# Optimization experiments

Hardware: AMD Instinct MI355X
Metric: run time of the kernel (lower is better)

## Reference

```python
"""Hybrid bidirectional encoder trunk: DEPTH layers, each = adaLN-modulated pre-RMSNorm parallel-mixer sub-layer
(differential attention with rotary || bidirectional S5 diagonal state space + GLU, merged by per-channel sigmoid gates,
one output projection) followed by an adaLN-modulated pre-RMSNorm ConvFFN sub-layer; final RMSNorm.

Inputs:  x (BATCH, SEQ, D_MODEL) float32, c (BATCH, D_MODEL) float32 conditioning vector, plus per-layer parameters
         stacked along a leading DEPTH axis.
Output:  (BATCH, SEQ, D_MODEL)
"""
import math
import jax, jax.numpy as jnp
from jax import lax

D_MODEL = 1024
BATCH = 8
SEQ = 4096
DEPTH = 2

N_HEADS = 8
HEAD_DIM = 64
ROPE_THETA = 10000.0
Q_BLOCK = 128
SSM_WIDTH = 512
SSM_GROUP = 16
SSM_GROUPS = SSM_WIDTH // SSM_GROUP
SSM_STATE = 64
DT_MIN = 1e-3
DT_MAX = 1e-1
D_FF = 2816
CONV_WIDTH = 3
EPS = 1e-6
SUBLN_EPS = 1e-5

QK_WIDTH = 2 * N_HEADS * HEAD_DIM
V_WIDTH = N_HEADS * 2 * HEAD_DIM
SPLIT_IDX = [QK_WIDTH, 2 * QK_WIDTH, 2 * QK_WIDTH + V_WIDTH,
             2 * QK_WIDTH + V_WIDTH + SSM_WIDTH, 2 * QK_WIDTH + V_WIDTH + SSM_WIDTH + D_MODEL]
IN_WIDTH = 2 * QK_WIDTH + V_WIDTH + SSM_WIDTH + 2 * D_MODEL


def rmsnorm(x, w, eps=EPS):
    xf = x.astype(jnp.float32)
    y = xf * lax.rsqrt(jnp.mean(xf * xf, axis=-1, keepdims=True) + eps)
    return (y * w.astype(jnp.float32)).astype(x.dtype)


def rope_tables(seq):
    half = HEAD_DIM // 2
    inv_freq = ROPE_THETA ** (-jnp.arange(0, half, dtype=jnp.float32) / half)
    ang = jnp.arange(seq, dtype=jnp.float32)[:, None] * inv_freq[None, :]
    return jnp.cos(ang)[:, None, :], jnp.sin(ang)[:, None, :]


def apply_rope(x, cos, sin):
    half = HEAD_DIM // 2
    x1, x2 = x[..., :half], x[..., half:]
    out = jnp.concatenate([x1 * cos - x2 * sin, x2 * cos + x1 * sin], axis=-1)
    return out.astype(x.dtype)


def diff_attention(q, k, v, lam, sub_w, lambda_init):
    B, S = q.shape[0], q.shape[1]
    nb = S // Q_BLOCK
    scale = 1.0 / math.sqrt(HEAD_DIM)
    qb = q.reshape(B, nb, Q_BLOCK, 2 * N_HEADS, HEAD_DIM).transpose(1, 0, 2, 3, 4)

    def attend_block(qblk):
        s = jnp.einsum('bqhd,bkhd->bhqk', qblk, k).astype(jnp.float32) * scale
        p = jax.nn.softmax(s, axis=-1).reshape(B, N_HEADS, 2, Q_BLOCK, S)
        a = p[:, :, 0] - lam * p[:, :, 1]
        return jnp.einsum('bhqk,bkhe->bqhe', a.astype(v.dtype), v)

    o = lax.map(attend_block, qb)
    o = o.transpose(1, 0, 2, 3, 4).reshape(B, S, N_HEADS, 2 * HEAD_DIM)
    o = rmsnorm(o, sub_w, SUBLN_EPS) * (1.0 - lambda_init)
    return o.reshape(B, S, V_WIDTH)


def s5_direction(u, lam_re, lam_im, log_dt, b_re, b_im, c_re, c_im, reverse):
    S = u.shape[0]
    lam_re = lam_re.astype(jnp.float32)
    lam_im = lam_im.astype(jnp.float32)
    dt = jnp.exp(log_dt.astype(jnp.float32))[:, None]
    mag = jnp.exp(lam_re * dt)
    ang = lam_im * dt
    abar_re = mag * jnp.cos(ang)
    abar_im = mag * jnp.sin(ang)
    den = lam_re * lam_re + lam_im * lam_im
    nr = abar_re - 1.0
    ni = abar_im
    f_re = (nr * lam_re + ni * lam_im) / den
    f_im = (ni * lam_re - nr * lam_im) / den
    b_re = b_re.astype(jnp.float32)
    b_im = b_im.astype(jnp.float32)
    bb_re = f_re[..., None] * b_re - f_im[..., None] * b_im
    bb_im = f_re[..., None] * b_im + f_im[..., None] * b_re
    bu_re = jnp.einsum('sbgn,gpn->sbgp', u, bb_re)
    bu_im = jnp.einsum('sbgn,gpn->sbgp', u, bb_im)
    G, P = abar_re.shape
    a_re = jnp.broadcast_to(abar_re[None, None], (S, 1, G, P))
    a_im = jnp.broadcast_to(abar_im[None, None], (S, 1, G, P))

    def combine(e1, e2):
        a1r, a1i, b1r, b1i = e1
        a2r, a2i, b2r, b2i = e2
        return (a2r * a1r - a2i * a1i,
                a2r * a1i + a2i * a1r,
                a2r * b1r - a2i * b1i + b2r,
                a2r * b1i + a2i * b1r + b2i)

    _, _, xr, xi = lax.associative_scan(combine, (a_re, a_im, bu_re, bu_im), axis=0, reverse=reverse)
    return (jnp.einsum('sbgp,gnp->sbgn', xr, c_re.astype(jnp.float32))
            - jnp.einsum('sbgp,gnp->sbgn', xi, c_im.astype(jnp.float32)))


def bidirectional_s5(u, lam_re, lam_im, log_dt, b_re, b_im, c_re, c_im, d_skip):
    B, S, _ = u.shape
    us = u.astype(jnp.float32).transpose(1, 0, 2).reshape(S, B, SSM_GROUPS, SSM_GROUP)
    y_fwd = s5_direction(us, lam_re[0], lam_im[0], log_dt[0], b_re[0], b_im[0], c_re[0], c_im[0], False)
    y_bwd = s5_direction(us, lam_re[1], lam_im[1], log_dt[1], b_re[1], b_im[1], c_re[1], c_im[1], True)
    y = y_fwd + y_bwd + d_skip.astype(jnp.float32).reshape(SSM_GROUPS, SSM_GROUP) * us
    return y.reshape(S, B, SSM_WIDTH).transpose(1, 0, 2).astype(u.dtype)


def depthwise_conv_centred(x, w, b):
    xp = jnp.pad(x, ((0, 0), (1, 1), (0, 0)))
    return xp[:, :-2] * w[0] + xp[:, 1:-1] * w[1] + xp[:, 2:] * w[2] + b


def setup_inputs(seed: int = 0) -> dict:
    key = jax.random.key(seed)
    ks = jax.random.split(key, 32)
    f32 = jnp.float32
    L, G, P, N = DEPTH, SSM_GROUPS, SSM_STATE, SSM_GROUP

    def nrm(k, shape, scale):
        return jax.random.normal(k, shape, f32) * scale

    n_idx = jnp.arange(P, dtype=f32)
    lam_re = -0.5 + 0.01 * jax.random.normal(ks[14], (L, 2, G, P), f32)
    lam_im = math.pi * n_idx + 0.01 * jax.random.normal(ks[15], (L, 2, G, P), f32)
    log_dt = jax.random.uniform(ks[16], (L, 2, G), f32, math.log(DT_MIN), math.log(DT_MAX))
    inv_sqrt2 = 1.0 / math.sqrt(2.0)

    return {
        "x": nrm(ks[0], (BATCH, SEQ, D_MODEL), 1.0),
        "c": nrm(ks[1], (BATCH, D_MODEL), 1.0),
        "norm1_w": 1.0 + nrm(ks[2], (L, D_MODEL), 0.01),
        "norm2_w": 1.0 + nrm(ks[3], (L, D_MODEL), 0.01),
        "ada_w": nrm(ks[4], (L, D_MODEL, 6 * D_MODEL), D_MODEL ** -0.5),
        "ada_b": nrm(ks[5], (L, 6 * D_MODEL), 0.01),
        "w_in": nrm(ks[6], (L, D_MODEL, IN_WIDTH), D_MODEL ** -0.5),
        "lam_q1": nrm(ks[7], (L, HEAD_DIM), 0.1),
        "lam_k1": nrm(ks[8], (L, HEAD_DIM), 0.1),
        "lam_q2": nrm(ks[9], (L, HEAD_DIM), 0.1),
        "lam_k2": nrm(ks[10], (L, HEAD_DIM), 0.1),
        "subln_w": 1.0 + nrm(ks[11], (L, 2 * HEAD_DIM), 0.01),
        "w_attn_out": nrm(ks[12], (L, V_WIDTH, D_MODEL), V_WIDTH ** -0.5),
        "ssm_lam_re": lam_re,
        "ssm_lam_im": lam_im,
        "ssm_log_dt": log_dt,
        "ssm_b_re": nrm(ks[17], (L, 2, G, P, N), N ** -0.5 * inv_sqrt2),
        "ssm_b_im": nrm(ks[18], (L, 2, G, P, N), N ** -0.5 * inv_sqrt2),
        "ssm_c_re": nrm(ks[19], (L, 2, G, N, P), P ** -0.5 * inv_sqrt2),
        "ssm_c_im": nrm(ks[20], (L, 2, G, N, P), P ** -0.5 * inv_sqrt2),
        "ssm_d": nrm(ks[21], (L, SSM_WIDTH), 1.0),
        "w_glu_a": nrm(ks[22], (L, SSM_WIDTH, D_MODEL), SSM_WIDTH ** -0.5),
        "w_glu_b": nrm(ks[23], (L, SSM_WIDTH, D_MODEL), SSM_WIDTH ** -0.5),
        "w_out": nrm(ks[24], (L, D_MODEL, D_MODEL), D_MODEL ** -0.5),
        "w_up": nrm(ks[25], (L, D_MODEL, 2 * D_FF), D_MODEL ** -0.5),
        "conv_w": nrm(ks[26], (L, CONV_WIDTH, 2 * D_FF), CONV_WIDTH ** -0.5),
        "conv_b": nrm(ks[27], (L, 2 * D_FF), 0.01),
        "w_down": nrm(ks[28], (L, D_FF, D_MODEL), D_FF ** -0.5),
        "final_w": 1.0 + nrm(ks[29], (D_MODEL,), 0.01),
    }


def reference(x, c, norm1_w, norm2_w, ada_w, ada_b, w_in, lam_q1, lam_k1, lam_q2, lam_k2, subln_w,
              w_attn_out, ssm_lam_re, ssm_lam_im, ssm_log_dt, ssm_b_re, ssm_b_im, ssm_c_re, ssm_c_im,
              ssm_d, w_glu_a, w_glu_b, w_out, w_up, conv_w, conv_b, w_down, final_w):
    B, S, _ = x.shape
    cos, sin = rope_tables(S)
    c_act = jax.nn.silu(c)
    for l in range(DEPTH):
        lambda_init = 0.8 - 0.6 * math.exp(-0.3 * l)
        mod = c_act @ ada_w[l] + ada_b[l]
        shift1, scale1, gate1, shift2, scale2, gate2 = [m[:, None, :] for m in jnp.split(mod, 6, axis=-1)]

        h = rmsnorm(x, norm1_w[l]) * (1.0 + scale1) + shift1
        proj = h @ w_in[l]
        q, k, v, u, g_attn, g_ssm = jnp.split(proj, SPLIT_IDX, axis=-1)

        q = apply_rope(q.reshape(B, S, 2 * N_HEADS, HEAD_DIM), cos, sin)
        k = apply_rope(k.reshape(B, S, 2 * N_HEADS, HEAD_DIM), cos, sin)
        v = v.reshape(B, S, N_HEADS, 2 * HEAD_DIM)
        lam = (jnp.exp(jnp.sum(lam_q1[l] * lam_k1[l]).astype(jnp.float32))
               - jnp.exp(jnp.sum(lam_q2[l] * lam_k2[l]).astype(jnp.float32)) + lambda_init)
        o_attn = diff_attention(q, k, v, lam, subln_w[l], lambda_init) @ w_attn_out[l]

        y = bidirectional_s5(u, ssm_lam_re[l], ssm_lam_im[l], ssm_log_dt[l], ssm_b_re[l], ssm_b_im[l],
                             ssm_c_re[l], ssm_c_im[l], ssm_d[l])
        y = jax.nn.gelu(y)
        o_ssm = (y @ w_glu_a[l]) * jax.nn.sigmoid(y @ w_glu_b[l])

        merged = jax.nn.sigmoid(g_attn) * o_attn + jax.nn.sigmoid(g_ssm) * o_ssm
        x = x + gate1 * (merged @ w_out[l])

        h = rmsnorm(x, norm2_w[l]) * (1.0 + scale2) + shift2
        up = depthwise_conv_centred(h @ w_up[l], conv_w[l], conv_b[l])
        val, gt = jnp.split(up, 2, axis=-1)
        x = x + gate2 * ((jax.nn.silu(gt) * val) @ w_down[l])
    return rmsnorm(x, final_w)
```

## Files before the change

### kernel.hip

```cpp
#include <hip/hip_runtime.h>
#include <hip/hip_cooperative_groups.h>
#include <cstdio>
#include <cstdint>
namespace cg = cooperative_groups;

#define LAS __attribute__((address_space(3)))
typedef unsigned short bf16_t;
typedef short bf16x8 __attribute__((ext_vector_type(8)));
typedef short s16x4 __attribute__((ext_vector_type(4)));
typedef float f32x2 __attribute__((ext_vector_type(2)));
typedef float f32x4 __attribute__((ext_vector_type(4)));
typedef float f32x16 __attribute__((ext_vector_type(16)));
typedef unsigned u32x2 __attribute__((ext_vector_type(2)));
typedef unsigned u32x4 __attribute__((ext_vector_type(4)));

constexpr int NB = 8, SEQ = 4096, DM = 1024, T = NB * SEQ, DFF = 2816, NUP = 2 * DFF, NWAVES = 8, NTHR = 512;
constexpr int CH = 32, NCH = SEQ / CH, KX = 768;
constexpr size_t MiB = 1u << 20;
constexpr size_t WS_MOD = 1 * MiB, WS_ROPE = 2 * MiB, WS_PW = 3 * MiB, WS_BB = 5 * MiB, WS_KM = 6 * MiB;
constexpr size_t WS_WQKVU = 8 * MiB, WS_WG = 15 * MiB, WS_WAO = 19 * MiB, WS_WGLU = 21 * MiB, WS_WOUT = 23 * MiB, WS_WUP = 25 * MiB, WS_WDOWN = 36 * MiB;
constexpr size_t WS_TMAT = 42 * MiB, WS_EMAT = 66 * MiB, WS_XN = 74 * MiB;
constexpr size_t WS_Q = 138 * MiB, WS_K = 202 * MiB, WS_V = 266 * MiB, WS_UEXT = 330 * MiB, WS_XLOC = 378 * MiB, WS_SCR = 410 * MiB;
constexpr size_t WS_UP = 138 * MiB, WS_ACT = 314 * MiB, WS_END = 490 * MiB;
constexpr int LDS_BYTES = 147456;
// ... 230 lines not shown
#define PK4(P, BASE, OUT) do { unsigned a0 = cvt_pk_bf16(P[BASE + 0], P[BASE + 1]), a1 = cvt_pk_bf16(P[BASE + 2], P[BASE + 3]);   \
    unsigned b0 = cvt_pk_bf16(P[BASE + 4], P[BASE + 5]), b1 = cvt_pk_bf16(P[BASE + 6], P[BASE + 7]);                              \
    auto r0 = __builtin_amdgcn_permlane32_swap(a0, b0, false, false); auto r1 = __builtin_amdgcn_permlane32_swap(a1, b1, false, false); \
    u32x4 w = {r0[0], r1[0], r0[1], r1[1]}; OUT = *reinterpret_cast<bf16x8*>(&w); } while (0)
    PK4(p0, 0, pa0); PK4(p0, 8, pa1); PK4(p1, 0, pa2); PK4(p1, 8, pa3);
#undef PK4
}
__device__ __forceinline__ void qkt(f32x16& p0, f32x16& p1, const char* Ks, const bf16x8* qr, int r32, int hi) {
    p0 = f32x16{}; p1 = f32x16{};
#pragma unroll
    for (int d0 = 0; d0 < 4; ++d0) { const int cb = (d0 * 16 + hi * 8) * 2;
        const bf16x8 b0 = *reinterpret_cast<const bf16x8*>(Ks + KSWZ(r32, cb));
        const bf16x8 b1 = *reinterpret_cast<const bf16x8*>(Ks + KSWZ(32 + r32, cb));
        p0 = __builtin_amdgcn_mfma_f32_32x32x16_bf16(b0, qr[d0], p0, 0, 0, 0);
        p1 = __builtin_amdgcn_mfma_f32_32x32x16_bf16(b1, qr[d0], p1, 0, 0, 0); }
}
__device__ __forceinline__ int v_st(int k, int c) { const int kk = (k & ~0xC) | ((k & 4) << 1) | ((k & 8) >> 1); return ((kk >> 3) * 4 + (c >> 5)) * 512 + ((kk & 7) * 32 + (c & 31)) * 2; }
__device__ __forceinline__ int v_rd_base(int lane) { return ((lane & 3) << 3) | (((lane >> 2) & 3) << 6) | (((lane >> 4) & 1) << 5) | (((lane >> 5) & 1) << 8); }
constexpr int v_rd_off(int d0, int ks, int half) { return d0 * 512 + ks * 4096 + half * 2048; }
template <int OFF> __device__ __forceinline__ s16x4 tr_read(int vb) {
    s16x4 r; asm volatile("ds_read_b64_tr_b16 %0, %1 offset:%2" : "=&v"(r) : "v"(vb), "i"(OFF) : "memory"); return r;
}
template <int D0> __device__ __forceinline__ void pv_one(f32x16& od, int vb, bf16x8 pa0, bf16x8 pa1, bf16x8 pa2, bf16x8 pa3) {
    const s16x4 l0 = tr_read<v_rd_off(D0, 0, 0)>(vb), h0 = tr_read<v_rd_off(D0, 0, 1)>(vb), l1 = tr_read<v_rd_off(D0, 1, 0)>(vb), h1 = tr_read<v_rd_off(D0, 1, 1)>(vb);
    const s16x4 l2 = tr_read<v_rd_off(D0, 2, 0)>(vb), h2 = tr_read<v_rd_off(D0, 2, 1)>(vb), l3 = tr_read<v_rd_off(D0, 3, 0)>(vb), h3 = tr_read<v_rd_off(D0, 3, 1)>(vb);
    asm volatile("s_waitcnt lgkmcnt(0)" ::: "memory"); SBAR();
#define PK(L, H) (bf16x8){L[0], L[1], L[2], L[3], H[0], H[1], H[2], H[3]}
    od = __builtin_amdgcn_mfma_f32_32x32x16_bf16(pa0, PK(l0, h0), od, 0, 0, 0);
    od = __builtin_amdgcn_mfma_f32_32x32x16_bf16(pa1, PK(l1, h1), od, 0, 0, 0);
    od = __builtin_amdgcn_mfma_f32_32x32x16_bf16(pa2, PK(l2, h2), od, 0, 0, 0);
    od = __builtin_amdgcn_mfma_f32_32x32x16_bf16(pa3, PK(l3, h3), od, 0, 0, 0);
#undef PK
}
__device__ __forceinline__ void pv_d0(f32x16* o, int vb, bf16x8 pa0, bf16x8 pa1, bf16x8 pa2, bf16x8 pa3) {
    pv_one<0>(o[0], vb, pa0, pa1, pa2, pa3); pv_one<1>(o[1], vb, pa0, pa1, pa2, pa3); pv_one<2>(o[2], vb, pa0, pa1, pa2, pa3); pv_one<3>(o[3], vb, pa0, pa1, pa2, pa3);
}

__device__ __forceinline__ void attn_pass(const bf16_t* __restrict__ Qb, const bf16_t* __restrict__ Kh, const bf16_t* __restrict__ Vh, f32x16 (&o)[4], float (&rli)[16], char* lds) {
    int tid = threadIdx.x; asm volatile("" : "+v"(tid));
    const int wid = tid >> 6, lane = tid & 63, r32 = lane & 31, hi = lane >> 5;
    char* V_lds = lds; char* K_lds = lds + 2 * SHM_V;
    float* ws = (float*)(lds + 2 * SHM_V + 2 * SHM_K) + wid * 64; float* li_l = ws; float* al_l = ws + 32;
    float m_reg = -1e30f, l_reg = 0; bf16x8 qr[4];
#pragma unroll
    for (int d = 0; d < 4; ++d) o[d] = f32x16{};
    const bf16_t* Qw = Qb + (long)(wid * QBLK + r32) * LD + hi * 8;
#pragma unroll
    for (int d0 = 0; d0 < 4; ++d0) qr[d0] = *reinterpret_cast<const bf16x8*>(Qw + d0 * 16);
    const int sr = tid >> 4, sc = (tid & 15) * 8, vst0 = v_st(sr, sc), vst1 = v_st(32 + sr, sc);
    const int kr = tid >> 3, kc = (tid & 7) * 8, kst = KSWZ(kr, kc * 2);
    const int vb0 = (int)(uintptr_t)V_lds + v_rd_base(lane);
    struct { bf16x8 vs0, vs1, ks0; } sr_[2];
#define SLOAD(i, k0) do { sr_[i].vs0 = *reinterpret_cast<const bf16x8*>(&Vh[(long)((k0) + sr) * LD + sc]); sr_[i].vs1 = *reinterpret_cast<const bf16x8*>(&Vh[(long)((k0) + 32 + sr) * LD + sc]); \
    sr_[i].ks0 = *reinterpret_cast<const bf16x8*>(&Kh[(long)((k0) + kr) * LD + kc]); } while (0)
#define SWRITE(b, i) do { *(bf16x8*)(V_lds + (b) * SHM_V + vst0) = sr_[i].vs0; *(bf16x8*)(V_lds + (b) * SHM_V + vst1) = sr_[i].vs1; *(bf16x8*)(K_lds + (b) * SHM_K + kst) = sr_[i].ks0; } while (0)
#define SWAIT() asm volatile("s_waitcnt vmcnt(3)" ::: "memory")
#define RESC(a) do { if (__any((a) < 1.f)) { if (hi == 0) al_l[r32] = (a); asm volatile("s_waitcnt lgkmcnt(0)" ::: "memory"); \
    _Pragma("unroll") for (int d = 0; d < 4; ++d) _Pragma("unroll") for (int r = 0; r < 16; ++r) o[d][r] *= al_l[crow(r, hi)]; } } while (0)
    f32x16 pA0, pA1, pB0, pB1; float mnA, mnB, alA, alB; bf16x8 pa0, pa1, pa2, pa3; const int NT = SEQ / KVBLK;
    constexpr int SE = 0, SO = 1;
    SLOAD(SE, 0); asm volatile("s_waitcnt vmcnt(0)" ::: "memory"); SWRITE(0, SE); __syncthreads();
    qkt(pA0, pA1, K_lds, qr, r32, hi); partialSM(pA0, pA1, m_reg, mnA, alA);
    SLOAD(SO, KVBLK); SLOAD(SE, 2 * KVBLK);
    SWAIT(); SWRITE(1, SO); __syncthreads();
    for (int j = 1; j + 1 < NT; j += 2) {
        SBAR(); qkt(pB0, pB1, K_lds + SHM_K, qr, r32, hi);
        finishSM(pA0, pA1, alA, l_reg, pa0, pa1, pa2, pa3); SBAR();
        SLOAD(SO, (j + 2) * KVBLK); SBAR();
        pv_d0(o, vb0, pa0, pa1, pa2, pa3); partialSM(pB0, pB1, m_reg, mnB, alB);
        __syncthreads(); SWAIT(); SWRITE(0, SE);
        RESC(alB); __syncthreads();
        SBAR(); qkt(pA0, pA1, K_lds, qr, r32, hi);
        finishSM(pB0, pB1, alB, l_reg, pa0, pa1, pa2, pa3); SBAR();
        if (j + 3 < NT) SLOAD(SE, (j + 3) * KVBLK); SBAR();
        pv_d0(o, vb0 + (int)SHM_V, pa0, pa1, pa2, pa3); partialSM(pA0, pA1, m_reg, mnA, alA);
        __syncthreads(); SWAIT(); SWRITE(1, SO);
        RESC(alA); __syncthreads();
    }
    SBAR(); qkt(pB0, pB1, K_lds + SHM_K, qr, r32, hi);
    finishSM(pA0, pA1, alA, l_reg, pa0, pa1, pa2, pa3); SBAR();
    pv_d0(o, vb0, pa0, pa1, pa2, pa3); partialSM(pB0, pB1, m_reg, mnB, alB);
    __syncthreads(); RESC(alB);
    finishSM(pB0, pB1, alB, l_reg, pa0, pa1, pa2, pa3); SBAR();
    pv_d0(o, vb0 + (int)SHM_V, pa0, pa1, pa2, pa3);
    if (hi == 0) li_l[r32] = l_reg; asm volatile("s_waitcnt lgkmcnt(0)" ::: "memory");
#pragma unroll
    for (int r = 0; r < 16; ++r) rli[r] = __builtin_amdgcn_rcpf(li_l[crow(r, hi)]);
    __syncthreads();
#undef SLOAD
#undef SWRITE
#undef SWAIT
#undef RESC
}

__device__ __forceinline__ void attn_unit(int b, int h, int qb, const bf16_t* Q, const bf16_t* K, const bf16_t* V, bf16_t* O, float* scr, float lam, float onem, const float* subw, char* lds) {
    int tid = threadIdx.x; asm volatile("" : "+v"(tid));
    const int wid = tid >> 6, lane = tid & 63, r32 = lane & 31, hi = lane >> 5;
    const size_t rowbase = (size_t)b * SEQ;
    f32x16 o[4]; float rli[16];
#pragma unroll 1
    for (int pass = 0; pass < 2; ++pass) {
        const int sub = 2 * h + pass;
        attn_pass(Q + (rowbase + (size_t)qb * 256) * LD + sub * 64, K + rowbase * LD + sub * 64, V + rowbase * LD + h * 128, o, rli, lds);
        int t2 = tid; asm volatile("" : "+v"(t2));
        const int lane2 = t2 & 63, r32b = lane2 & 31, hib = lane2 >> 5, wid2 = t2 >> 6;
        float* sp = scr + (size_t)t2 * 64;
        if (pass == 0) {
#pragma unroll
            for (int d0 = 0; d0 < 4; ++d0)
#pragma unroll
                for (int r4 = 0; r4 < 4; ++r4) *(f32x4*)(sp + d0 * 16 + r4 * 4) = (f32x4){o[d0][4 * r4] * rli[4 * r4], o[d0][4 * r4 + 1] * rli[4 * r4 + 1], o[d0][4 * r4 + 2] * rli[4 * r4 + 2], o[d0][4 * r4 + 3] * rli[4 * r4 + 3]};
        } else {
            float ss[16];
#pragma unroll
            for (int r = 0; r < 16; ++r) ss[r] = 0.f;
#pragma unroll
            for (int d0 = 0; d0 < 4; ++d0)
#pragma unroll
                for (int r4 = 0; r4 < 4; ++r4) { const f32x4 o1 = *(const f32x4*)(sp + d0 * 16 + r4 * 4);
#pragma unroll
                    for (int q = 0; q < 4; ++q) { const int r = 4 * r4 + q; const float v = o1[q] - lam * (o[d0][r] * rli[r]); o[d0][r] = v; ss[r] += v * v; } }
#pragma unroll
            for (int r = 0; r < 16; ++r) {
#pragma unroll
                for (int x = 1; x < 32; x <<= 1) ss[r] += __shfl_xor(ss[r], x);
                ss[r] = rsqrtf(ss[r] * (1.0f / 128.0f) + 1e-5f) * onem; }
            bf16_t* Ow = O + (rowbase + (size_t)qb * 256 + wid2 * QBLK + 4 * hib) * LD + h * 128 + r32b;
#pragma unroll
            for (int d0 = 0; d0 < 4; ++d0) { const float sw = subw[d0 * 32 + r32b];
#pragma unroll
                for (int r = 0; r < 16; ++r) { const unsigned w = cvt_pk_bf16(o[d0][r] * ss[r] * sw, 0.f); Ow[(size_t)((r & 3) + 8 * (r >> 2)) * LD + d0 * 32] = (bf16_t)(w & 0xffffu); } }
        }
    }
}
#undef SBAR
}

__device__ __forceinline__ void transpose_item(const float* W, const float* W2, int K, int ldw, int coff, int sel, int ndst, bf16_t* WT, LAS float* scr, int item, int lane) {
    const int nblk = ndst / 32, kb = item / nblk, nb = item % nblk, k0 = 64 * kb, n0 = 32 * nb;
    const int nd = n0 + (lane & 31); int sc = nd + coff; const float* Wp = W;
    if (sel == 1 && nd < 2048) { const int j = nd & 63; sc = (nd & ~63) + (j & 1) * 32 + (j >> 1); }
    if (sel == 2) { sc = (nd >> 5) * 16 + (nd & 15); if ((nd >> 4) & 1) Wp = W2; }
#pragma unroll 8
    for (int i = 0; i < 32; ++i) { const int kk = 2 * i + (lane >> 5); scr[kk * 33 + (lane & 31)] = Wp[(size_t)(k0 + kk) * ldw + sc]; }
    asm volatile("s_waitcnt lgkmcnt(0)" ::: "memory");
    const int c = lane & 7;
#pragma unroll
    for (int j = 0; j < 4; ++j) { const int n = (lane >> 3) + 8 * j; const LAS float* s = scr + (8 * c) * 33 + n;
        u32x4 o; o.x = cvt_pk_bf16(s[0 * 33], s[1 * 33]); o.y = cvt_pk_bf16(s[2 * 33], s[3 * 33]); o.z = cvt_pk_bf16(s[4 * 33], s[5 * 33]); o.w = cvt_pk_bf16(s[6 * 33], s[7 * 33]);
        *(u32x4*)(WT + (size_t)(n0 + n) * K + k0 + 8 * c) = o; }
    asm volatile("s_waitcnt lgkmcnt(0)" ::: "memory");
}

__global__ void __launch_bounds__(NTHR, 2) mega(Params P) {
    extern __shared__ __attribute__((aligned(16))) unsigned char lds_raw[];
    cg::grid_group grid = cg::this_grid();
    LAS unsigned char* lds = (LAS unsigned char*)lds_raw;
    const int G = gridDim.x, bx = blockIdx.x; const int vcu = (G % 8 == 0) ? (bx % 8) * (G / 8) + bx / 8 : bx;
    const int NGW = G * NWAVES; const long NGT = (long)G * NTHR;
    float* xo = P.out;
#define PH_INIT unsigned char* ws = P.ws; int tid = threadIdx.x; int L = l; asm volatile("" : "+s"(ws), "+v"(tid), "+s"(L)); \
    const int lane = tid & 63, wave = __builtin_amdgcn_readfirstlane(tid >> 6); const int gw = vcu * NWAVES + wave; const long gtid = (long)vcu * NTHR + tid; (void)lane; (void)gw; (void)gtid; \
    float* MOD = (float*)(ws + WS_MOD); float* ROPE = (float*)(ws + WS_ROPE); f32x2* PW = (f32x2*)(ws + WS_PW); f32x2* BB = (f32x2*)(ws + WS_BB); float* KM = (float*)(ws + WS_KM); \
    bf16_t* WQKVU = (bf16_t*)(ws + WS_WQKVU); bf16_t* WG = (bf16_t*)(ws + WS_WG); bf16_t* WAO = (bf16_t*)(ws + WS_WAO); bf16_t* WGLU = (bf16_t*)(ws + WS_WGLU); \
    bf16_t* WOUT = (bf16_t*)(ws + WS_WOUT); bf16_t* WUP = (bf16_t*)(ws + WS_WUP); bf16_t* WDOWN = (bf16_t*)(ws + WS_WDOWN); \
    bf16_t* TMAT = (bf16_t*)(ws + WS_TMAT); bf16_t* EMAT = (bf16_t*)(ws + WS_EMAT); bf16_t* XN = (bf16_t*)(ws + WS_XN); \
    bf16_t* QB = (bf16_t*)(ws + WS_Q); bf16_t* KB = (bf16_t*)(ws + WS_K); bf16_t* VB = (bf16_t*)(ws + WS_V); bf16_t* UEXT = (bf16_t*)(ws + WS_UEXT); \
    float* XLOC = (float*)(ws + WS_XLOC); bf16_t* YB = (bf16_t*)(ws + WS_XLOC); float* SCR = (float*)(ws + WS_SCR); \
    bf16_t* UPH = (bf16_t*)(ws + WS_UP); bf16_t* ACT = (bf16_t*)(ws + WS_ACT); \
    (void)MOD; (void)ROPE; (void)PW; (void)BB; (void)KM; (void)WQKVU; (void)WG; (void)WAO; (void)WGLU; (void)WOUT; (void)WUP; (void)WDOWN; (void)TMAT; (void)EMAT; (void)XN; (void)QB; (void)KB; (void)VB; (void)UEXT; (void)XLOC; (void)YB; (void)SCR; (void)UPH; (void)ACT
#define MAKE_E pg8::Epi E{}; E.layer = L; E.Q = QB; E.Kb = KB; E.Vb = VB; E.Uext = UEXT; E.Y = YB; E.UPh = UPH; E.xloc = XLOC; E.rope = ROPE; E.xout = xo

#define RUN_GEMM(A_, Bt_, lda_, ldb_, K_, nM_, nN_, ngrp_, epi_) do { pg8::Gemm g_{A_, Bt_, lda_, ldb_, K_, nM_, nN_, ngrp_}; pg8::Order S_; S_.init(g_, G, bx); pg8::gemm_phase(lds, g_, S_, epi_); } while (0)

#pragma unroll 1
    for (int l = 0; l < 2; ++l) {
        const float lambda_init = (l == 0) ? 0.2f : 0.35550906759f;
        {
            PH_INIT;
            LAS float* scr = (LAS float*)(lds + wave * 16384);
            const int I1 = 16 * 112, I2 = 16 * 64, I3 = 16 * 32, I4 = 8 * 64, I5 = 16 * 32, I6 = 16 * 176, I7 = 44 * 32, NI = I1 + I2 + I3 + I4 + I5 + I6 + I7;
            const float* win = P.in[I_WIN] + (size_t)L * DM * 5632;
            for (int it = gw; it < NI; it += NGW) {
                int r = it;
                if (r < I1) { transpose_item(win, nullptr, 1024, 5632, 0, 1, 3584, WQKVU, scr, r, lane); continue; } r -= I1;
                if (r < I2) { transpose_item(win, nullptr, 1024, 5632, 3584, 0, 2048, WG, scr, r, lane); continue; } r -= I2;
                if (r < I3) { transpose_item(P.in[I_WAO] + (size_t)L * DM * DM, nullptr, 1024, 1024, 0, 0, 1024, WAO, scr, r, lane); continue; } r -= I3;
                if (r < I4) { transpose_item(P.in[I_WGA] + (size_t)L * 512 * DM, P.in[I_WGB] + (size_t)L * 512 * DM, 512, 1024, 0, 2, 2048, WGLU, scr, r, lane); continue; } r -= I4;
                if (r < I5) { transpose_item(P.in[I_WOUT] + (size_t)L * DM * DM, nullptr, 1024, 1024, 0, 0, 1024, WOUT, scr, r, lane); continue; } r -= I5;
                if (r < I6) { transpose_item(P.in[I_WUP] + (size_t)L * DM * NUP, nullptr, 1024, NUP, 0, 0, NUP, WUP, scr, r, lane); continue; } r -= I6;
                transpose_item(P.in[I_WDOWN] + (size_t)L * DFF * DM, nullptr, DFF, 1024, 0, 0, 1024, WDOWN, scr, r, lane);
            }
            for (long i = gtid; i < 2 * 32 * 33 * 64; i += NGT) {
                const int p = (int)(i & 63); const int tau = (int)((i >> 6) % 33); const int dg = (int)(i / (64 * 33));
                const size_t li = ((size_t)L * 64 + dg) * 64 + p; const float lr = P.in[I_SLRE][li], lim = P.in[I_SLIM][li]; const float dt = expf(P.in[I_SLDT][L * 64 + dg]);
                const float mag = expf(lr * dt * (float)tau), ang = (lim * dt) * (float)tau;
                PW[i] = (f32x2){mag * cosf(ang), mag * sinf(ang)};
            }
            for (long i = gtid; i < 2 * 32 * 64 * 16; i += NGT) {
                const int p = (int)((i >> 4) & 63); const int dg = (int)(i >> 10);
                const size_t li = ((size_t)L * 64 + dg) * 64 + p; const float lr = P.in[I_SLRE][li], lim = P.in[I_SLIM][li]; const float dt = expf(P.in[I_SLDT][L * 64 + dg]);
                const float mag = expf(lr * dt), ang = lim * dt; const float ar = mag * cosf(ang), ai = mag * sinf(ang);
                const float den = lr * lr + lim * lim, nr = ar - 1.0f, ni_ = ai;
                const float fre = (nr * lr + ni_ * lim) / den, fim = (ni_ * lr - nr * lim) / den;
                const size_t bi = (size_t)L * 2 * 32 * 64 * 16 + i; const float br = P.in[I_SBRE][bi], bim = P.in[I_SBIM][bi];
                BB[i] = (f32x2){fre * br - fim * bim, fre * bim + fim * br};
            }
            if (L == 0) {
                for (long i = gtid; i < SEQ * 32; i += NGT) { const int s = (int)(i >> 5), f = (int)(i & 31);
                    const float inv = powf(10000.0f, -(float)f / 32.0f); const float ang = (float)s * inv; ROPE[2 * i] = cosf(ang); ROPE[2 * i + 1] = sinf(ang); }
                LAS float* cact = (LAS float*)lds; LAS float* red = (LAS float*)(lds + 32768);
                __syncthreads();
                for (int it = bx; it < 192; it += G) {
                    const int ll = it / 96, j0 = (it % 96) * 64;
                    for (int i = tid; i < NB * DM; i += NTHR) { const float cv = P.in[I_C][i]; cact[i] = cv / (1.0f + expf(-cv)); }
                    __syncthreads();
                    float a[NB];
#pragma unroll
                    for (int b = 0; b < NB; ++b) a[b] = 0.f;
                    const float* aw = P.in[I_ADAW] + (size_t)ll * DM * 6144 + j0 + lane;
                    for (int k = wave * 128; k < wave * 128 + 128; ++k) { const float wv = aw[(size_t)k * 6144];
#pragma unroll
                        for (int b = 0; b < NB; ++b) a[b] += cact[b * DM + k] * wv; }
#pragma unroll
                    for (int b = 0; b < NB; ++b) red[(wave * NB + b) * 64 + lane] = a[b];
                    __syncthreads();
                    { const int b = tid >> 6; float s = P.in[I_ADAB][ll * 6144 + j0 + lane];
#pragma unroll
                      for (int w = 0; w < NWAVES; ++w) s += red[(w * NB + b) * 64 + lane];
                      MOD[((size_t)ll * NB + b) * 6144 + j0 + lane] = s; }
                    __syncthreads();
                }
            }
        }
        grid.sync();
        {
            PH_INIT;
            const float* xin = (L == 0) ? P.in[I_X] : xo; const float* nw = P.in[I_N1W] + L * DM;
            for (int m = gw; m < T; m += NGW) {
                const int b = m >> 12; const f32x4* xr = (const f32x4*)(xin + (size_t)m * DM) + lane; f32x4 v[4]; float s = 0.f;
#pragma unroll
                for (int j = 0; j < 4; ++j) { v[j] = xr[64 * j]; s += (v[j][0] * v[j][0] + v[j][1] * v[j][1]) + (v[j][2] * v[j][2] + v[j][3] * v[j][3]); }
                const float r = rsqrtf(wave_sum(s) * (1.0f / DM) + 1e-6f);
                const float* md = MOD + ((size_t)L * NB + b) * 6144;
#pragma unroll
                for (int j = 0; j < 4; ++j) { const int col = lane * 4 + 256 * j; const f32x4 w4 = *(const f32x4*)(nw + col), sh = *(const f32x4*)(md + col), sc = *(const f32x4*)(md + 1024 + col);
                    const f32x4 hv = v[j] * r * w4 * (sc + 1.0f) + sh; u32x2 w; w.x = cvt_pk_bf16(hv[0], hv[1]); w.y = cvt_pk_bf16(hv[2], hv[3]); *(u32x2*)(XN + (size_t)m * DM + col) = w; }
            }
            for (long i = gtid; i < 2 * 32 * 32 * 256; i += NGT) {
                const int ni = (int)(i & 15), no = (int)((i >> 4) & 15), tau = (int)((i >> 8) & 31), dg = (int)(i >> 13);
                const float* cre = P.in[I_SCRE] + (((size_t)L * 64 + dg) * 16 + no) * 64; const float* cim = P.in[I_SCIM] + (((size_t)L * 64 + dg) * 16 + no) * 64;
                const f32x2* pw = PW + ((size_t)dg * 33 + tau) * 64; const f32x2* bb = BB + (size_t)dg * 1024 + ni; float acc = 0.f;
                for (int p = 0; p < 64; ++p) { const f32x2 w = pw[p], bv = bb[p * 16]; const float cr = cre[p], ci = cim[p]; const float zr = cr * w.x - ci * w.y, zi = cr * w.y + ci * w.x; acc += zr * bv.x - zi * bv.y; }
                KM[i] = acc;
            }
            for (long i = gtid; i < 32 * 256 * 64; i += NGT) {
                const int k8 = (int)(i & 63), n = (int)((i >> 6) & 255), g = (int)(i >> 14); const int dir = n >> 7, ri = (n >> 6) & 1, p = n & 63; const int s = k8 >> 1, ni0 = (k8 & 1) * 8;
                const int e = dir == 0 ? (CH - 1 - s) : s; const f32x2 w = PW[((size_t)(dir * 32 + g) * 33 + e) * 64 + p]; const f32x2* bb = BB + ((size_t)(dir * 32 + g) * 64 + p) * 16 + ni0;
                float o[8];
#pragma unroll
                for (int q = 0; q < 8; ++q) { const f32x2 bv = bb[q]; o[q] = ri == 0 ? (w.x * bv.x - w.y * bv.y) : (w.x * bv.y + w.y * bv.x); }
                u32x4 ov; ov.x = cvt_pk_bf16(o[0], o[1]); ov.y = cvt_pk_bf16(o[2], o[3]); ov.z = cvt_pk_bf16(o[4], o[5]); ov.w = cvt_pk_bf16(o[6], o[7]);
                *(u32x4*)(EMAT + ((size_t)g * 256 + n) * 512 + k8 * 8) = ov;
            }
            for (long i = gtid; i < 32 * 512 * 32; i += NGT) {
                const int c8 = (int)(i & 31), n = (int)((i >> 5) & 511), g = (int)(i >> 14); const int t = n >> 4, no = n & 15; const int dir = c8 >> 4, ri = (c8 >> 3) & 1, p0 = (c8 & 7) * 8;
                const int e = dir == 0 ? (t + 1) : (CH - t); const f32x2* pw = PW + ((size_t)(dir * 32 + g) * 33 + e) * 64 + p0;
                const float* cre = P.in[I_SCRE] + ((((size_t)L * 2 + dir) * 32 + g) * 16 + no) * 64 + p0; const float* cim = P.in[I_SCIM] + ((((size_t)L * 2 + dir) * 32 + g) * 16 + no) * 64 + p0;
                float o[8];
#pragma unroll
                for (int q = 0; q < 8; ++q) { const f32x2 w = pw[q]; const float cr = cre[q], ci = cim[q]; o[q] = ri == 0 ? (cr * w.x - ci * w.y) : -(cr * w.y + ci * w.x); }
                u32x4 ov; ov.x = cvt_pk_bf16(o[0], o[1]); ov.y = cvt_pk_bf16(o[2], o[3]); ov.z = cvt_pk_bf16(o[4], o[5]); ov.w = cvt_pk_bf16(o[6], o[7]);
                *(u32x4*)(TMAT + ((size_t)g * 512 + n) * KX + 512 + c8 * 8) = ov;
            }
        }
        grid.sync();
        { PH_INIT; MAKE_E; E.mode = 1; RUN_GEMM(XN, WQKVU, 1024, 1024, 1024, 128, 14, 1, E); }
        grid.sync();
        { PH_INIT; MAKE_E; E.mode = 2; RUN_GEMM(UEXT, EMAT, KX, 512, 512, 4, 1, 32, E); }
        {
            PH_INIT;
            const float* dsk = P.in[I_SD] + L * 512;
            for (long i = gtid; i < 32 * 512 * 64; i += NGT) {
                const int k8 = (int)(i & 63), n = (int)((i >> 6) & 511), g = (int)(i >> 15); const int t = n >> 4, no = n & 15, s = k8 >> 1, ni0 = (k8 & 1) * 8;
                float o[8];
                if (t != s) { const int dir = t > s ? 0 : 1, tau = t > s ? t - s : s - t; const float* km = KM + ((((size_t)(dir * 32 + g)) * 32 + tau) * 16 + no) * 16 + ni0;
#pragma unroll
                    for (int q = 0; q < 8; ++q) o[q] = km[q];
                } else { const float* k0 = KM + (((size_t)(g) * 32) * 16 + no) * 16 + ni0; const float* k1 = KM + (((size_t)(32 + g) * 32) * 16 + no) * 16 + ni0;
#pragma unroll
                    for (int q = 0; q < 8; ++q) o[q] = k0[q] + k1[q] + ((ni0 + q) == no ? dsk[g * 16 + no] : 0.f);
                }
                u32x4 ov; ov.x = cvt_pk_bf16(o[0], o[1]); ov.y = cvt_pk_bf16(o[2], o[3]); ov.z = cvt_pk_bf16(o[4], o[5]); ov.w = cvt_pk_bf16(o[6], o[7]);
                *(u32x4*)(TMAT + ((size_t)g * 512 + n) * KX + k8 * 8) = ov;
            }
        }
        grid.sync();
        {
            PH_INIT;
            const long i = gtid;
            if (i < 32 * NB * 2 * 64) {
                const int p = (int)(i & 63), dir = (int)((i >> 6) & 1), b = (int)((i >> 7) & 7), g = (int)(i >> 10);
                const f32x2 al = PW[((size_t)(dir * 32 + g) * 33 + CH) * 64 + p];
                float xr = 0.f, xi = 0.f;
                const float* xl = XLOC + ((size_t)g * (NB * NCH) + b * NCH) * 256 + dir * 128 + p;
                bf16_t* ue = UEXT + ((size_t)g * (NB * NCH) + b * NCH) * KX + 512 + dir * 128 + p;
#pragma unroll 4
                for (int cc = 0; cc < NCH; ++cc) {
                    const int c = dir == 0 ? cc : NCH - 1 - cc;
                    const float lr = xl[(size_t)c * 256], li = xl[(size_t)c * 256 + 64];
                    ue[(size_t)c * KX] = (bf16_t)(cvt_pk_bf16(xr, 0.f) & 0xffffu); ue[(size_t)c * KX + 64] = (bf16_t)(cvt_pk_bf16(xi, 0.f) & 0xffffu);
                    const float nr = al.x * xr - al.y * xi + lr, nim = al.x * xi + al.y * xr + li; xr = nr; xi = nim;
                }
            }
        }
        grid.sync();
        {
            PH_INIT;
            float s1 = wave_sum(P.in[I_LQ1][L * 64 + lane] * P.in[I_LK1][L * 64 + lane]), s2 = wave_sum(P.in[I_LQ2][L * 64 + lane] * P.in[I_LK2][L * 64 + lane]);
            const float lam = expf(s1) - expf(s2) + lambda_init;
            for (int i = 0; i < 4; ++i) { const int u = i * G + vcu; if (u >= 1024) break; const int bh = u >> 4, qb = u & 15;
                att::attn_unit(bh >> 3, bh & 7, qb, QB, KB, VB, QB, SCR + (size_t)bx * 32768, lam, 1.0f - lambda_init, P.in[I_SUBW] + L * 128, (char*)lds_raw); }
            __syncthreads();
        }
        { PH_INIT; MAKE_E; E.mode = 3; RUN_GEMM(UEXT, TMAT, KX, KX, KX, 4, 2, 32, E); }
        grid.sync();
        { PH_INIT; MAKE_E; E.mode = 4; RUN_GEMM(XN, WG, 1024, 1024, 1024, 128, 8, 1, E); }
        grid.sync();
        { PH_INIT; MAKE_E; E.mode = 5; RUN_GEMM(YB, WGLU, 512, 512, 512, 128, 8, 1, E); }
        grid.sync();
        { PH_INIT; MAKE_E; E.mode = 6; RUN_GEMM(QB, WAO, 1024, 1024, 1024, 128, 4, 1, E); }
        grid.sync();
        { PH_INIT; MAKE_E; E.mode = 7; E.gate = MOD + (size_t)L * NB * 6144 + 2048; E.base = (L == 0) ? P.in[I_X] : xo; RUN_GEMM(KB, WOUT, 1024, 1024, 1024, 128, 4, 1, E); }
        grid.sync();
        {
            PH_INIT;
            const float* nw = P.in[I_N2W] + L * DM;
            for (int m = gw; m < T; m += NGW) {
                const int b = m >> 12; const f32x4* xr = (const f32x4*)(xo + (size_t)m * DM) + lane; f32x4 v[4]; float s = 0.f;
#pragma unroll
                for (int j = 0; j < 4; ++j) { v[j] = xr[64 * j]; s += (v[j][0] * v[j][0] + v[j][1] * v[j][1]) + (v[j][2] * v[j][2] + v[j][3] * v[j][3]); }
                const float r = rsqrtf(wave_sum(s) * (1.0f / DM) + 1e-6f);
                const float* md = MOD + ((size_t)L * NB + b) * 6144 + 3072;
#pragma unroll
                for (int j = 0; j < 4; ++j) { const int col = lane * 4 + 256 * j; const f32x4 w4 = *(const f32x4*)(nw + col), sh = *(const f32x4*)(md + col), sc = *(const f32x4*)(md + 1024 + col);
                    const f32x4 hv = v[j] * r * w4 * (sc + 1.0f) + sh; u32x2 w; w.x = cvt_pk_bf16(hv[0], hv[1]); w.y = cvt_pk_bf16(hv[2], hv[3]); *(u32x2*)(XN + (size_t)m * DM + col) = w; }
            }
        }
        grid.sync();
#pragma unroll 1
        for (int hf = 0; hf < 2; ++hf) {
            { PH_INIT; MAKE_E; E.mode = 8; RUN_GEMM(XN + (size_t)hf * 16384 * DM, WUP, 1024, 1024, 1024, 64, 22, 1, E); }
            grid.sync();
            {
                PH_INIT;
                const float* cw = P.in[I_CONVW] + (size_t)L * 3 * NUP; const float* cb = P.in[I_CONVB] + (size_t)L * NUP;
                for (long it = gtid; it < 1024L * 352; it += NGT) {
                    const int rb = (int)(it / 352), jc = (int)(it % 352), j = jc * 8, r0 = rb * 16;
                    float wv[3][8], wg[3][8], bv[8], bg[8];
#pragma unroll
                    for (int k = 0; k < 3; ++k)
#pragma unroll
                        for (int q = 0; q < 8; ++q) { wv[k][q] = cw[k * NUP + j + q]; wg[k][q] = cw[k * NUP + DFF + j + q]; }
#pragma unroll
                    for (int q = 0; q < 8; ++q) { bv[q] = cb[j + q]; bg[q] = cb[DFF + j + q]; }
                    u32x4 pv_, pg_, cv_, cg_, nv_, ng_;
                    const u32x4 z4 = (u32x4){0u, 0u, 0u, 0u};
                    if ((r0 & (SEQ - 1)) != 0) { pv_ = *(const u32x4*)(UPH + (size_t)(r0 - 1) * NUP + j); pg_ = *(const u32x4*)(UPH + (size_t)(r0 - 1) * NUP + DFF + j); } else { pv_ = z4; pg_ = z4; }
                    cv_ = *(const u32x4*)(UPH + (size_t)r0 * NUP + j); cg_ = *(const u32x4*)(UPH + (size_t)r0 * NUP + DFF + j);
#pragma unroll 1
                    for (int r = r0; r < r0 + 16; ++r) {
                        if (((r + 1) & (SEQ - 1)) != 0) { nv_ = *(const u32x4*)(UPH + (size_t)(r + 1) * NUP + j); ng_ = *(const u32x4*)(UPH + (size_t)(r + 1) * NUP + DFF + j); } else { nv_ = z4; ng_ = z4; }
                        float o[8];
#pragma unroll
                        for (int q2 = 0; q2 < 4; ++q2) {
                            const float v0 = wv[0][2 * q2] * bf_lo(pv_[q2]) + wv[1][2 * q2] * bf_lo(cv_[q2]) + wv[2][2 * q2] * bf_lo(nv_[q2]) + bv[2 * q2];
                            const float v1 = wv[0][2 * q2 + 1] * bf_hi(pv_[q2]) + wv[1][2 * q2 + 1] * bf_hi(cv_[q2]) + wv[2][2 * q2 + 1] * bf_hi(nv_[q2]) + bv[2 * q2 + 1];
                            const float g0 = wg[0][2 * q2] * bf_lo(pg_[q2]) + wg[1][2 * q2] * bf_lo(cg_[q2]) + wg[2][2 * q2] * bf_lo(ng_[q2]) + bg[2 * q2];
                            const float g1 = wg[0][2 * q2 + 1] * bf_hi(pg_[q2]) + wg[1][2 * q2 + 1] * bf_hi(cg_[q2]) + wg[2][2 * q2 + 1] * bf_hi(ng_[q2]) + bg[2 * q2 + 1];
                            o[2 * q2] = g0 * sigmoidf_(g0) * v0; o[2 * q2 + 1] = g1 * sigmoidf_(g1) * v1;
                        }
                        u32x4 ov; ov.x = cvt_pk_bf16(o[0], o[1]); ov.y = cvt_pk_bf16(o[2], o[3]); ov.z = cvt_pk_bf16(o[4], o[5]); ov.w = cvt_pk_bf16(o[6], o[7]);
                        *(u32x4*)(ACT + ((size_t)hf * 16384 + r) * DFF + j) = ov;
                        pv_ = cv_; pg_ = cg_; cv_ = nv_; cg_ = ng_;
                    }
                }
            }
            grid.sync();
        }
        { PH_INIT; MAKE_E; E.mode = 7; E.gate = MOD + (size_t)L * NB * 6144 + 5120; E.base = xo; RUN_GEMM(ACT, WDOWN, DFF, DFF, DFF, 128, 4, 1, E); }
        grid.sync();
    }
    {
        const int l = 2;
        PH_INIT;
        const float* nw = P.in[I_FINW];
        for (int m = gw; m < T; m += NGW) {
            f32x4* xr = (f32x4*)(xo + (size_t)m * DM) + lane; f32x4 v[4]; float s = 0.f;
#pragma unroll
            for (int j = 0; j < 4; ++j) { v[j] = xr[64 * j]; s += (v[j][0] * v[j][0] + v[j][1] * v[j][1]) + (v[j][2] * v[j][2] + v[j][3] * v[j][3]); }
            const float r = rsqrtf(wave_sum(s) * (1.0f / DM) + 1e-6f);
#pragma unroll
            for (int j = 0; j < 4; ++j) { const f32x4 w4 = *(const f32x4*)(nw + lane * 4 + 256 * j); xr[64 * j] = v[j] * r * w4; }
        }
    }
}

extern "C" void kernel_launch(void* const* d_in, const int* in_sizes, int n_in, void* d_out, int out_size, void* d_ws, size_t ws_size, hipStream_t stream) {
    static int grid = 0;
    if (grid == 0) {
        if (n_in != 29 || out_size != T * DM || ws_size < WS_END) { fprintf(stderr, "kernel_launch: unexpected shapes n_in %d out %d ws %zu (need %zu)\n", n_in, out_size, ws_size, (size_t)WS_END); grid = -1; return; }
        int dev = 0, cus = 0, per_cu = 0;
        (void)hipGetDevice(&dev); (void)hipDeviceGetAttribute(&cus, hipDeviceAttributeMultiprocessorCount, dev);
        if (hipFuncSetAttribute((const void*)mega, hipFuncAttributeMaxDynamicSharedMemorySize, LDS_BYTES) != hipSuccess) { fprintf(stderr, "kernel_launch: hipFuncSetAttribute failed\n"); grid = -1; return; }
        (void)hipOccupancyMaxActiveBlocksPerMultiprocessor(&per_cu, (const void*)mega, NTHR, LDS_BYTES);
        if (per_cu < 1) { fprintf(stderr, "kernel_launch: occupancy query says %d blocks per CU\n", per_cu); per_cu = 1; }
        (void)hipGetLastError();
        grid = cus;
    }
    if (grid < 0) return;
    Params p{};
    for (int i = 0; i < 29; ++i) p.in[i] = (const float*)d_in[i];
    p.out = (float*)d_out; p.ws = (unsigned char*)d_ws;
    void* args[] = {&p};
    hipError_t e = hipLaunchCooperativeKernel((const void*)mega, dim3(grid), dim3(NTHR), args, LDS_BYTES, stream);
    if (e != hipSuccess) fprintf(stderr, "cooperative launch failed: %s (grid %d)\n", hipGetErrorString(e), grid);
}
```

Baseline: 6.460 ms.

## Replace cooperative grid.sync with hierarchical per-XCD atomic barrier

```diff
diff --git a/kernel.hip b/kernel.hip
--- a/kernel.hip
+++ b/kernel.hip
@@ -406,6 +406,62 @@
     asm volatile("s_waitcnt lgkmcnt(0)" ::: "memory");
 }
 
+#define XB_TMO      128
+#define XB_XCNT(j)  (256  + 64 * (j))
+#define XB_XSUB(j)  (1280 + 64 * (j))
+#define XB_XGEN(j)  (2304 + 64 * (j))
+#define XB_TOP      3328
+#define XB_TOPGEN   3392
+#define XCD_BAR_WORDS 3456
+#define XB_SPIN_CAP (1u << 22)
+__device__ __forceinline__ unsigned xb_ld(unsigned* p)              { return __hip_atomic_load(p, __ATOMIC_RELAXED, __HIP_MEMORY_SCOPE_AGENT); }
+__device__ __forceinline__ unsigned xb_add(unsigned* p, unsigned v) { return __hip_atomic_fetch_add(p, v, __ATOMIC_RELAXED, __HIP_MEMORY_SCOPE_AGENT); }
+__device__ __forceinline__ unsigned xb_xcc_id() { return (unsigned)__builtin_amdgcn_s_getreg((3 << 11) | 20) & 0xFu; }
+#define XB_SPIN(cond, bar) do { unsigned _sp = 0; while (cond) { __builtin_amdgcn_s_sleep(1); \
+    if ((++_sp & 255u) == 0u) { if (xb_ld(&(bar)[XB_TMO])) break; if (_sp > XB_SPIN_CAP) { atomicAdd(&(bar)[XB_TMO], 1u); break; } } } } while (0)
+struct XcdBarrier { unsigned* bar; unsigned x; volatile LAS unsigned* st; };
+__device__ __forceinline__ void xcd_barrier_complete(unsigned* bar, unsigned x, unsigned& nloc, unsigned& nx) {
+    const unsigned G = gridDim.x * gridDim.y * gridDim.z;
+    unsigned sum, cnt, mine, sp = 0u;
+    for (;;) {
+        sum = 0u; cnt = 0u; mine = 0u;
+#pragma unroll
+        for (unsigned j = 0; j < 16; ++j) { const unsigned c = xb_ld(&bar[XB_XCNT(j)]); sum += c; cnt += (c > 0u) ? 1u : 0u; mine = (j == x) ? c : mine; }
+        if (sum == G) break;
+        __builtin_amdgcn_s_sleep(1);
+        if ((++sp & 255u) == 0u) { if (xb_ld(&bar[XB_TMO])) break; if (sp > XB_SPIN_CAP) { atomicAdd(&bar[XB_TMO], 1u); break; } }
+    }
+    nloc = mine > 0u ? mine : 1u; nx = cnt > 0u ? cnt : 1u;
+}
+__device__ __forceinline__ void xcd_barrier(const XcdBarrier& b) {
+    asm volatile("s_waitcnt vmcnt(0)" ::: "memory");
+    __syncthreads();
+    if (threadIdx.x == 0) {
+        unsigned* bar = b.bar;
+        __builtin_amdgcn_s_waitcnt(0);
+        unsigned nloc = b.st[0], nx = b.st[1];
+        if (nloc == 0u) { xcd_barrier_complete(bar, b.x, nloc, nx); b.st[0] = nloc; b.st[1] = nx; }
+        const unsigned old = xb_add(&bar[XB_XSUB(b.x)], 1u);
+        const unsigned gen = old / nloc;
+        if (old + 1u == (gen + 1u) * nloc) {
+            __builtin_amdgcn_fence(__ATOMIC_RELEASE, "agent");
+            asm volatile("s_waitcnt vmcnt(0)" ::: "memory");
+            const unsigned og = xb_add(&bar[XB_TOP], 1u);
+            const unsigned tg = og / nx;
+            if (og + 1u == (tg + 1u) * nx) xb_add(&bar[XB_TOPGEN], 1u);
+            else XB_SPIN(xb_ld(&bar[XB_TOPGEN]) == tg, bar);
+            __builtin_amdgcn_fence(__ATOMIC_ACQUIRE, "agent");
+            xb_add(&bar[XB_XGEN(b.x)], 1u);
+            asm volatile("s_waitcnt vmcnt(0)" ::: "memory");
+        } else {
+            XB_SPIN(xb_ld(&bar[XB_XGEN(b.x)]) == gen, bar);
+            __builtin_amdgcn_fence(__ATOMIC_ACQUIRE, "agent");
+            asm volatile("s_waitcnt vmcnt(0)" ::: "memory");
+        }
+    }
+    __syncthreads();
+}
+
 __global__ void __launch_bounds__(NTHR, 2) mega(Params P) {
     extern __shared__ __attribute__((aligned(16))) unsigned char lds_raw[];
     cg::grid_group grid = cg::this_grid();
@@ -413,6 +469,13 @@
     const int G = gridDim.x, bx = blockIdx.x; const int vcu = (G % 8 == 0) ? (bx % 8) * (G / 8) + bx / 8 : bx;
     const int NGW = G * NWAVES; const long NGT = (long)G * NTHR;
     float* xo = P.out;
+    { unsigned* bw = (unsigned*)P.ws; if (bx == 0) for (int i = threadIdx.x; i < XCD_BAR_WORDS; i += NTHR) __hip_atomic_store(bw + i, 0u, __ATOMIC_RELAXED, __HIP_MEMORY_SCOPE_AGENT);
+      if (threadIdx.x < 2) ((volatile LAS unsigned*)(lds + LDS_BYTES - 64))[threadIdx.x] = 0u; }
+    __threadfence();
+    grid.sync();
+    XcdBarrier xbar; xbar.bar = (unsigned*)P.ws; xbar.x = xb_xcc_id(); xbar.st = (volatile LAS unsigned*)(lds + LDS_BYTES - 64);
+    if (threadIdx.x == 0) (void)xb_add(&xbar.bar[XB_XCNT(xbar.x)], 1u);
+#define GRID_BAR() xcd_barrier(xbar)
 #define PH_INIT unsigned char* ws = P.ws; int tid = threadIdx.x; int L = l; asm volatile("" : "+s"(ws), "+v"(tid), "+s"(L)); \
     const int lane = tid & 63, wave = __builtin_amdgcn_readfirstlane(tid >> 6); const int gw = vcu * NWAVES + wave; const long gtid = (long)vcu * NTHR + tid; (void)lane; (void)gw; (void)gtid; \
     float* MOD = (float*)(ws + WS_MOD); float* ROPE = (float*)(ws + WS_ROPE); f32x2* PW = (f32x2*)(ws + WS_PW); f32x2* BB = (f32x2*)(ws + WS_BB); float* KM = (float*)(ws + WS_KM); \
@@ -487,7 +550,7 @@
                 }
             }
         }
-        grid.sync();
+        GRID_BAR();
         {
             PH_INIT;
             const float* xin = (L == 0) ? P.in[I_X] : xo; const float* nw = P.in[I_N1W] + L * DM;
@@ -528,9 +591,9 @@
                 *(u32x4*)(TMAT + ((size_t)g * 512 + n) * KX + 512 + c8 * 8) = ov;
             }
         }
-        grid.sync();
+        GRID_BAR();
         { PH_INIT; MAKE_E; E.mode = 1; RUN_GEMM(XN, WQKVU, 1024, 1024, 1024, 128, 14, 1, E); }
-        grid.sync();
+        GRID_BAR();
         { PH_INIT; MAKE_E; E.mode = 2; RUN_GEMM(UEXT, EMAT, KX, 512, 512, 4, 1, 32, E); }
         {
             PH_INIT;
@@ -549,7 +612,7 @@
                 *(u32x4*)(TMAT + ((size_t)g * 512 + n) * KX + k8 * 8) = ov;
             }
         }
-        grid.sync();
+        GRID_BAR();
         {
             PH_INIT;
             const long i = gtid;
@@ -568,7 +631,7 @@
                 }
             }
         }
-        grid.sync();
+        GRID_BAR();
         {
             PH_INIT;
             float s1 = wave_sum(P.in[I_LQ1][L * 64 + lane] * P.in[I_LK1][L * 64 + lane]), s2 = wave_sum(P.in[I_LQ2][L * 64 + lane] * P.in[I_LK2][L * 64 + lane]);
@@ -578,15 +641,15 @@
             __syncthreads();
         }
         { PH_INIT; MAKE_E; E.mode = 3; RUN_GEMM(UEXT, TMAT, KX, KX, KX, 4, 2, 32, E); }
-        grid.sync();
+        GRID_BAR();
         { PH_INIT; MAKE_E; E.mode = 4; RUN_GEMM(XN, WG, 1024, 1024, 1024, 128, 8, 1, E); }
-        grid.sync();
+        GRID_BAR();
         { PH_INIT; MAKE_E; E.mode = 5; RUN_GEMM(YB, WGLU, 512, 512, 512, 128, 8, 1, E); }
-        grid.sync();
+        GRID_BAR();
         { PH_INIT; MAKE_E; E.mode = 6; RUN_GEMM(QB, WAO, 1024, 1024, 1024, 128, 4, 1, E); }
-        grid.sync();
+        GRID_BAR();
         { PH_INIT; MAKE_E; E.mode = 7; E.gate = MOD + (size_t)L * NB * 6144 + 2048; E.base = (L == 0) ? P.in[I_X] : xo; RUN_GEMM(KB, WOUT, 1024, 1024, 1024, 128, 4, 1, E); }
-        grid.sync();
+        GRID_BAR();
         {
             PH_INIT;
             const float* nw = P.in[I_N2W] + L * DM;
@@ -601,11 +664,11 @@
                     const f32x4 hv = v[j] * r * w4 * (sc + 1.0f) + sh; u32x2 w; w.x = cvt_pk_bf16(hv[0], hv[1]); w.y = cvt_pk_bf16(hv[2], hv[3]); *(u32x2*)(XN + (size_t)m * DM + col) = w; }
             }
         }
-        grid.sync();
+        GRID_BAR();
 #pragma unroll 1
         for (int hf = 0; hf < 2; ++hf) {
             { PH_INIT; MAKE_E; E.mode = 8; RUN_GEMM(XN + (size_t)hf * 16384 * DM, WUP, 1024, 1024, 1024, 64, 22, 1, E); }
-            grid.sync();
+            GRID_BAR();
             {
                 PH_INIT;
                 const float* cw = P.in[I_CONVW] + (size_t)L * 3 * NUP; const float* cb = P.in[I_CONVB] + (size_t)L * NUP;
@@ -640,10 +703,10 @@
                     }
                 }
             }
-            grid.sync();
+            GRID_BAR();
         }
         { PH_INIT; MAKE_E; E.mode = 7; E.gate = MOD + (size_t)L * NB * 6144 + 5120; E.base = xo; RUN_GEMM(ACT, WDOWN, DFF, DFF, DFF, 128, 4, 1, E); }
-        grid.sync();
+        GRID_BAR();
     }
     {
         const int l = 2;
```

Result: faster. 5.976 ms (-7.5%).
